# Kernel tuning notes

Hardware: AMD Instinct MI355X
Metric: run time of the kernel (lower is better)

Reference implementation:

```python
import jax, jax.numpy as jnp
from jax import lax
import numpy as np

D_MODEL = 1024
BATCH = 8
SEQ = 4096
DEPTH = 1

GRID_W = 64
CTX_LEN = 256
EPS = 1e-6
ROPE_THETA = 10000.0
V_HEAD_DIM = 128
QK_NOPE_DIM = 128
QK_ROPE_DIM = 64
Q_LORA_RANK = 256
KV_LORA_RANK = 256
MLA_HEADS = D_MODEL // (2 * V_HEAD_DIM)
MLA_WIDTH = MLA_HEADS * V_HEAD_DIM
QK_HEAD_DIM = QK_NOPE_DIM + QK_ROPE_DIM
Q_BLOCK = 128
HGRN_KEY_DIM = 128
HGRN_VAL_DIM = 128
HGRN_HEADS = D_MODEL // (2 * HGRN_VAL_DIM)
HGRN_WIDTH = HGRN_HEADS * HGRN_KEY_DIM
CHUNK = 64
MIX_WIDTH = MLA_WIDTH + HGRN_HEADS * HGRN_VAL_DIM
IN_SIZES = (Q_LORA_RANK, KV_LORA_RANK, QK_ROPE_DIM,
            HGRN_WIDTH, HGRN_WIDTH, HGRN_WIDTH, HGRN_WIDTH, HGRN_WIDTH)
IN_COLS = sum(IN_SIZES)
D_FF = -(-8 * D_MODEL // (3 * 256)) * 256


def rmsnorm(x, g):
    x32 = x.astype(jnp.float32)
    y = x32 * lax.rsqrt(jnp.mean(x32 * x32, axis=-1, keepdims=True) + EPS)
    return (y * g.astype(jnp.float32)).astype(x.dtype)


def modulate(h, shift, scale):
    return h * (1.0 + scale) + shift


def axial_rope_2d(n):
    rows = n // GRID_W
    row = jnp.broadcast_to(jnp.arange(rows)[:, None], (rows, GRID_W)).reshape(n)
    col = jnp.broadcast_to(jnp.arange(GRID_W)[None, :], (rows, GRID_W)).reshape(n)
    axis_dim = QK_ROPE_DIM // 2
    inv = 1.0 / (ROPE_THETA ** (jnp.arange(0, axis_dim, 2, dtype=jnp.float32) / axis_dim))
    ang = jnp.concatenate([row.astype(jnp.float32)[:, None] * inv,
                           col.astype(jnp.float32)[:, None] * inv], axis=-1)
    return jnp.cos(ang), jnp.sin(ang)


def apply_rope(x, cos, sin):
    if x.ndim == 4:
        cos, sin = cos[:, None, :], sin[:, None, :]
    nf = QK_ROPE_DIM // 4
    x32 = x.astype(jnp.float32)
    outs = []
    for a in range(2):
        xa = x32[..., a * 2 * nf:(a + 1) * 2 * nf]
        c, s = cos[..., a * nf:(a + 1) * nf], sin[..., a * nf:(a + 1) * nf]
        x1, x2 = xa[..., :nf], xa[..., nf:]
        outs.append(jnp.concatenate([x1 * c - x2 * s, x2 * c + x1 * s], axis=-1))
    return jnp.concatenate(outs, axis=-1).astype(x.dtype)


def attend_blocks(q, k, v):
    B, N, H, dq = q.shape
    nb = N // Q_BLOCK
    scale = 1.0 / float(np.sqrt(dq))
    qb = jnp.moveaxis(q.reshape(B, nb, Q_BLOCK, H, dq), 1, 0)

    def one(qblk):
        s = jnp.einsum('bqhd,bkhd->bhqk', qblk, k).astype(jnp.float32) * scale
        p = jax.nn.softmax(s, axis=-1).astype(v.dtype)
        return jnp.einsum('bhqk,bkhd->bqhd', p, v)

    o = lax.map(one, qb)
    return jnp.moveaxis(o, 0, 1).reshape(B, N, H, v.shape[-1])


def gla_chunked(q, k, v, log_f, s0):
    B, T, H, dk = q.shape
    dv = v.shape[-1]
    nc = T // CHUNK

    def to_chunks(t):
        return jnp.moveaxis(t.reshape(B, nc, CHUNK, H, t.shape[-1]), 1, 0)

    mask = jnp.tril(jnp.ones((CHUNK, CHUNK), dtype=bool))

    def step(S, inp):
        qc, kc, vc, gc = inp
        b = jnp.cumsum(gc, axis=1)
        b_ref = b[:, CHUNK // 2 - 1][:, None]
        b_last = b[:, -1]
        o_inter = jnp.einsum('bchk,bhkv->bchv', qc * jnp.exp(b), S)
        A = jnp.einsum('bthk,bshk->bhts', qc * jnp.exp(b - b_ref), kc * jnp.exp(b_ref - b))
        A = jnp.where(mask, A, 0.0)
        o_intra = jnp.einsum('bhts,bshv->bthv', A, vc)
        S_new = jnp.exp(b_last)[..., None] * S + jnp.einsum(
            'bshk,bshv->bhkv', kc * jnp.exp(b_last[:, None] - b), vc)
        return S_new, o_inter + o_intra

    s_fin, o = lax.scan(step, s0, (to_chunks(q), to_chunks(k), to_chunks(v), to_chunks(log_f)))
    return s_fin, jnp.moveaxis(o, 0, 1).reshape(B, T, H, dv)


def scan_direction(q, k, v, log_f, s0, reverse):
    if reverse:
        q, k, v, log_f = (jnp.flip(t, axis=1) for t in (q, k, v, log_f))
    s_fin, o = gla_chunked(q, k, v, log_f, s0)
    if reverse:
        o = jnp.flip(o, axis=1)
    return s_fin, o


def token_mixer(h_lat, h_ctx, cos, sin, layer, w_in, g_qn, w_uq, g_kvn, w_ukv,
                lb_fwd, lb_bwd, g_on, w_out, with_ctx_out):
    B, N, _ = h_lat.shape
    L = h_ctx.shape[1]
    offs = [int(v) for v in np.cumsum(IN_SIZES)[:-1]]
    cq_l, ckv_l, kpe_l, hq_l, hi_l, hg_l, ff_l, fb_l = jnp.split(h_lat @ w_in, offs, axis=-1)
    cq_c, ckv_c, kpe_c, hq_c, hi_c, hg_c, ff_c, fb_c = jnp.split(h_ctx @ w_in, offs, axis=-1)

    def mla_q(cq, n):
        q = (rmsnorm(cq, g_qn) @ w_uq).reshape(B, n, MLA_HEADS, QK_HEAD_DIM)
        return q[..., :QK_NOPE_DIM], q[..., QK_NOPE_DIM:]

    def mla_kv(ckv, n):
        kv = (rmsnorm(ckv, g_kvn) @ w_ukv).reshape(B, n, MLA_HEADS, QK_NOPE_DIM + V_HEAD_DIM)
        return kv[..., :QK_NOPE_DIM], kv[..., QK_NOPE_DIM:]

    def full_k(k_nope, k_pe, n):
        k_pe = jnp.broadcast_to(k_pe[:, :, None, :], (B, n, MLA_HEADS, QK_ROPE_DIM))
        return jnp.concatenate([k_nope, k_pe], axis=-1)

    qn_l, qr_l = mla_q(cq_l, N)
    q_lat = jnp.concatenate([qn_l, apply_rope(qr_l, cos, sin)], axis=-1)
    kn_l, v_l = mla_kv(ckv_l, N)
    k_lat = full_k(kn_l, apply_rope(kpe_l, cos, sin), N)
    kn_c, v_c = mla_kv(ckv_c, L)
    k_ctx = full_k(kn_c, kpe_c, L)
    K = jnp.concatenate([k_ctx, k_lat], axis=1)
    V = jnp.concatenate([v_c, v_l], axis=1)
    o_mla_lat = attend_blocks(q_lat, K, V).reshape(B, N, MLA_WIDTH)

    def heads(t, n):
        return t.astype(jnp.float32).reshape(B, n, HGRN_HEADS, HGRN_KEY_DIM)

    def gates(fraw, lb_tab, n):
        lb = jnp.cumsum(jax.nn.softmax(lb_tab.astype(jnp.float32), axis=0), axis=0)[layer]
        f = lb + (1.0 - lb) * jax.nn.sigmoid(fraw.astype(jnp.float32))
        return heads(1.0 - f, n), heads(jnp.log(f), n)

    s0 = jnp.zeros((B, HGRN_HEADS, HGRN_KEY_DIM, HGRN_VAL_DIM), jnp.float32)
    q_hl, v_hl = heads(hq_l, N), heads(hi_l, N)
    q_hc, v_hc = heads(hq_c, L), heads(hi_c, L)
    o_h_lat = 0.0
    o_h_ctx = 0.0
    for fr_l, fr_c, lb_tab, rev in ((ff_l, ff_c, lb_fwd, False), (fb_l, fb_c, lb_bwd, True)):
        k_c, lf_c = gates(fr_c, lb_tab, L)
        s_ctx, o_c = scan_direction(q_hc, k_c, v_hc, lf_c, s0, rev)
        k_l, lf_l = gates(fr_l, lb_tab, N)
        _, o_l = scan_direction(q_hl, k_l, v_hl, lf_l, s_ctx, rev)
        o_h_lat = o_h_lat + o_l
        o_h_ctx = o_h_ctx + o_c

    def hgrn_out(o, hg, n):
        o = rmsnorm(o, g_on).astype(hg.dtype).reshape(B, n, HGRN_HEADS * HGRN_VAL_DIM)
        return o * jax.nn.silu(hg)

    lat_out = jnp.concatenate([o_mla_lat, hgrn_out(o_h_lat, hg_l, N)], axis=-1) @ w_out
    if not with_ctx_out:
        return lat_out, None
    qn_c, qr_c = mla_q(cq_c, L)
    q_ctx = jnp.concatenate([qn_c, qr_c], axis=-1)
    o_mla_ctx = attend_blocks(q_ctx, k_ctx, v_c).reshape(B, L, MLA_WIDTH)
    ctx_out = jnp.concatenate([o_mla_ctx, hgrn_out(o_h_ctx, hg_c, L)], axis=-1) @ w_out
    return lat_out, ctx_out


def swiglu(h, w_gate, w_up, w_down):
    return (jax.nn.silu(h @ w_gate) * (h @ w_up)) @ w_down


def setup_inputs(seed: int = 0) -> dict:
    key = jax.random.key(seed)
    ks = jax.random.split(key, 24)

    def nrm(k, shape, scale):
        return jax.random.normal(k, shape, jnp.float32) * scale

    def gain(k, shape):
        return 1.0 + nrm(k, shape, 0.05)

    return {
        "x": nrm(ks[0], (BATCH, SEQ, D_MODEL), 1.0),
        "c": nrm(ks[1], (BATCH, D_MODEL), 1.0),
        "ctx": nrm(ks[2], (BATCH, CTX_LEN, D_MODEL), 1.0),
        "c_ctx": nrm(ks[3], (D_MODEL,), 1.0),
        "w_mod": nrm(ks[4], (DEPTH, D_MODEL, 6 * D_MODEL), 0.5 * D_MODEL ** -0.5),
        "b_mod": nrm(ks[5], (DEPTH, 6 * D_MODEL), 0.02),
        "g_norm_mix": gain(ks[6], (DEPTH, D_MODEL)),
        "g_norm_ffn": gain(ks[7], (DEPTH, D_MODEL)),
        "w_in": nrm(ks[8], (DEPTH, D_MODEL, IN_COLS), D_MODEL ** -0.5),
        "g_q_norm": gain(ks[9], (DEPTH, Q_LORA_RANK)),
        "w_uq": nrm(ks[10], (DEPTH, Q_LORA_RANK, MLA_HEADS * QK_HEAD_DIM), Q_LORA_RANK ** -0.5),
        "g_kv_norm": gain(ks[11], (DEPTH, KV_LORA_RANK)),
        "w_ukv": nrm(ks[12], (DEPTH, KV_LORA_RANK, MLA_HEADS * (QK_NOPE_DIM + V_HEAD_DIM)), KV_LORA_RANK ** -0.5),
        "lb_fwd": nrm(ks[13], (DEPTH + 1, HGRN_WIDTH), 0.1),
        "lb_bwd": nrm(ks[14], (DEPTH + 1, HGRN_WIDTH), 0.1),
        "g_hgrn_norm": gain(ks[15], (DEPTH, HGRN_VAL_DIM)),
        "w_out": nrm(ks[16], (DEPTH, MIX_WIDTH, D_MODEL), MIX_WIDTH ** -0.5),
        "w_gate": nrm(ks[17], (DEPTH, D_MODEL, D_FF), D_MODEL ** -0.5),
        "w_up": nrm(ks[18], (DEPTH, D_MODEL, D_FF), D_MODEL ** -0.5),
        "w_down": nrm(ks[19], (DEPTH, D_FF, D_MODEL), D_FF ** -0.5),
        "g_final": gain(ks[20], (D_MODEL,)),
    }


def reference(x, c, ctx, c_ctx, w_mod, b_mod, g_norm_mix, g_norm_ffn, w_in, g_q_norm, w_uq,
              g_kv_norm, w_ukv, lb_fwd, lb_bwd, g_hgrn_norm, w_out, w_gate, w_up, w_down, g_final):
    N = x.shape[1]
    cos, sin = axial_rope_2d(N)
    for layer in range(DEPTH):
        mod = jax.nn.silu(c) @ w_mod[layer] + b_mod[layer]
        sh1, sc1, gt1, sh2, sc2, gt2 = jnp.split(mod[:, None, :], 6, axis=-1)
        mod_c = jax.nn.silu(c_ctx) @ w_mod[layer] + b_mod[layer]
        csh1, csc1, cgt1, csh2, csc2, cgt2 = jnp.split(mod_c, 6, axis=-1)
        update_ctx = layer < DEPTH - 1

        h = modulate(rmsnorm(x, g_norm_mix[layer]), sh1, sc1)
        hc = modulate(rmsnorm(ctx, g_norm_mix[layer]), csh1, csc1)
        mix_lat, mix_ctx = token_mixer(h, hc, cos, sin, layer, w_in[layer], g_q_norm[layer],
                                       w_uq[layer], g_kv_norm[layer], w_ukv[layer],
                                       lb_fwd, lb_bwd, g_hgrn_norm[layer], w_out[layer], update_ctx)
        x = x + gt1 * mix_lat
        h2 = modulate(rmsnorm(x, g_norm_ffn[layer]), sh2, sc2)
        x = x + gt2 * swiglu(h2, w_gate[layer], w_up[layer], w_down[layer])
        if update_ctx:
            ctx = ctx + cgt1 * mix_ctx
            hc2 = modulate(rmsnorm(ctx, g_norm_ffn[layer]), csh2, csc2)
            ctx = ctx + cgt2 * swiglu(hc2, w_gate[layer], w_up[layer], w_down[layer])
    return rmsnorm(x, g_final)
```

## Files before the change

kernel.hip:

```cpp
#include <hip/hip_runtime.h>
#include <hip/hip_cooperative_groups.h>
#include <hip/hip_bf16.h>
#include <cstdio>
#include <cstdint>
namespace cg = cooperative_groups;
namespace pg8 {
#define PG8_LAS __attribute__((address_space(3)))
typedef unsigned short bf16_t;
typedef short bf16x8 __attribute__((ext_vector_type(8)));
typedef float f32x4 __attribute__((ext_vector_type(4)));
typedef unsigned u32x4 __attribute__((ext_vector_type(4)));
constexpr int BM = 256, BK = 64, HALF = 128, HTB = HALF * BK * 2  , STAGE_BYTES = 8 * HTB, NXCD = 8, WGM = 8;

__host__ __device__ __forceinline__ int lds_byte(int r, int c) { const int st = (r >> 4) * 2 + (c >> 5), rr = r & 15, cc = c & 31, ob = rr * 64 + cc * 2; return st * 1024 + (ob ^ (((ob >> 9) & 1) << 5)); }
__host__ __device__ __forceinline__ void stage_rc(int b, int& R, int& C) { const int st = b / 1024, sb = b % 1024, swz = sb ^ (((sb >> 9) & 1) << 5); R = (st >> 1) * 16 + swz / 64; C = (st & 1) * 32 + (swz % 64) / 2; }
__host__ __device__ __forceinline__ int perm32(int rho) { const int n = rho >> 4, i = rho & 15; return 8 * (i >> 2) + 4 * n + (i & 3); }

struct Unit { int pm, pn; };
struct Gemm { const bf16_t* A; const bf16_t* Bt; int M, N, K; };

struct StaticOrder {
    int nM, nN, nwg, G, c;
    __host__ __device__ void init(int M, int N, int G_, int c_) { nM = M / BM; nN = N / BM; nwg = nM * nN; G = G_; c = c_; }
    __host__ __device__ bool next(int i, Unit& u) const {
        const long L = (long)i * G + c; if (L >= nwg) return false;
        int wgid = (int)L; { const int q = nwg / NXCD, r = nwg % NXCD, xcd = wgid % NXCD, off = wgid / NXCD; wgid = (xcd < r ? xcd * (q + 1) : r * (q + 1) + (xcd - r) * q) + off; }
        const int nig = WGM * nN, gid = wgid / nig, fm = gid * WGM, gsz = (nM - fm) < WGM ? (nM - fm) : WGM;
        u.pm = fm + ((wgid % nig) % gsz); u.pn = (wgid % nig) / gsz; return true;
    }
    __device__ __forceinline__ void a_ready(const Unit&) const {}
    __device__ __forceinline__ void done(const Unit&) const {}
};

__device__ __forceinline__ unsigned cvt_pk_bf16(float lo, float hi) { unsigned r; asm volatile("v_cvt_pk_bf16_f32 %0, %1, %2" : "=v"(r) : "v"(lo), "v"(hi)); return r; }
typedef float f32x2 __attribute__((ext_vector_type(2)));
template <class Epi, class Sched, bool ALIGN_EPI = false, bool SP2 = false>
__device__ __forceinline__ void gemm_phase(PG8_LAS unsigned char* lds, const Gemm g, const Sched& S, const Epi& E) {
    const int tid = threadIdx.x, wid = __builtin_amdgcn_readfirstlane(tid >> 6), lane = tid & 63, wr = wid >> 2, wc = wid & 3, fr = lane & 15, fq = lane >> 4;
    const int K = g.K, nt = K / BK;
    unsigned voffA[2], voffB[2];
#pragma unroll
    for (int i = 0; i < 2; ++i) { int R, C; stage_rc(tid * 16 + i * 8192, R, C); const int Rb = Epi::PERM ? ((R & ~31) + perm32(R & 31)) : R;
        voffA[i] = (unsigned)(R * K + C) * 2u; voffB[i] = (unsigned)(Rb * K + C) * 2u; }
    const size_t kstep = (size_t)(BK * 2);
    const size_t hstep = (size_t)HALF * K * 2;
    const size_t tstep = 2 * hstep;
    const unsigned ldsw = (unsigned)wid * 1024u;
    const int aoff = lds_byte(wr * 64 + fr, fq * 8), boff = lds_byte(wc * 32 + fr, fq * 8);
#define PG8_SA(b, h) (((b) * 2 + (h)) * HTB)
#define PG8_SB(b, h) ((4 + (b) * 2 + (h)) * HTB)
#define PG8_STAGE(bufoff, gbase, voff) do { _Pragma("unroll") for (int _i = 0; _i < 2; ++_i) \
        __builtin_amdgcn_global_load_lds((const unsigned*)((const char*)(gbase) + (voff)[_i]), (PG8_LAS unsigned*)(lds + (bufoff) + ldsw + _i * 8192), 16, 0, 0); } while (0)
#define PG8_LDA(dst, b, h) do { _Pragma("unroll") for (int m = 0; m < 4; ++m) _Pragma("unroll") for (int k = 0; k < 2; ++k) dst[m][k] = *(const PG8_LAS bf16x8*)(lds + PG8_SA(b, h) + aoff + m * 2048 + k * 1024); } while (0)
#define PG8_LDB(dst, b, h) do { _Pragma("unroll") for (int n = 0; n < 2; ++n) _Pragma("unroll") for (int k = 0; k < 2; ++k) dst[n][k] = *(const PG8_LAS bf16x8*)(lds + PG8_SB(b, h) + boff + n * 2048 + k * 1024); } while (0)
#define PG8_MMA(ai, bj, At, Bt) do { __builtin_amdgcn_s_setprio(1); _Pragma("unroll") for (int m = 0; m < 4; ++m) _Pragma("unroll") for (int n = 0; n < 2; ++n) _Pragma("unroll") for (int k = 0; k < 2; ++k) \
        acc[ai][bj][m][n] = __builtin_amdgcn_mfma_f32_16x16x32_bf16(Bt[n][k], At[m][k], acc[ai][bj][m][n], 0, 0, 0); __builtin_amdgcn_s_setprio(0); } while (0)
#define PG8_WAIT_V(n) asm volatile("s_waitcnt vmcnt(" #n ")" ::: "memory")
#define PG8_WAIT_L(n) asm volatile("s_waitcnt lgkmcnt(" #n ")" ::: "memory")
#define PG8_BAR __builtin_amdgcn_s_barrier()
#define PG8_SCHED __builtin_amdgcn_sched_barrier(0)
    Unit cur, nxt; int ui = 0;
    if (!S.next(0, cur)) return;
    f32x4 acc[2][2][4][2];
#pragma unroll
    for (int a = 0; a < 2; ++a)
#pragma unroll
        for (int b = 0; b < 2; ++b)
#pragma unroll
            for (int m = 0; m < 4; ++m)
#pragma unroll
                for (int n = 0; n < 2; ++n) acc[a][b][m][n] = (f32x4){0.f, 0.f, 0.f, 0.f};
    bf16x8 At[4][2], B0[2][2], B1[2][2];
    const char* cA = (const char*)g.A + (size_t)cur.pm * tstep; const char* cB = (const char*)g.Bt + (size_t)cur.pn * tstep;
    S.a_ready(cur);
    if constexpr (SP2) {
        PG8_STAGE(PG8_SB(0, 0), cB, voffB); PG8_STAGE(PG8_SB(0, 1), cB + hstep, voffB); PG8_STAGE(PG8_SA(0, 0), cA, voffA); PG8_STAGE(PG8_SA(0, 1), cA + hstep, voffA);
        if (wr == 1) PG8_BAR;
        PG8_WAIT_V(2); PG8_BAR;
        PG8_STAGE(PG8_SB(1, 0), cB + kstep, voffB); PG8_STAGE(PG8_SA(1, 0), cA + kstep, voffA); PG8_STAGE(PG8_SB(1, 1), cB + hstep + kstep, voffB);
        PG8_WAIT_V(6); PG8_BAR;
    } else {
        PG8_STAGE(PG8_SB(0, 0), cB, voffB); PG8_STAGE(PG8_SA(0, 0), cA, voffA); PG8_STAGE(PG8_SB(0, 1), cB + hstep, voffB); PG8_STAGE(PG8_SA(0, 1), cA + hstep, voffA);
        if (wr == 1) PG8_BAR;
        PG8_WAIT_V(4); PG8_BAR;
        PG8_STAGE(PG8_SB(1, 0), cB + kstep, voffB); PG8_STAGE(PG8_SA(1, 0), cA + kstep, voffA); PG8_STAGE(PG8_SB(1, 1), cB + hstep + kstep, voffB);
        PG8_WAIT_V(6); PG8_BAR;
    }
    for (;;) {
        const bool has_next = S.next(ui + 1, nxt);
        const char* nA = has_next ? (const char*)g.A + (size_t)nxt.pm * tstep : cA; const char* nB = has_next ? (const char*)g.Bt + (size_t)nxt.pn * tstep : cB;
#pragma unroll 1
        for (int t = 0; t < nt; t += 2) {
            const bool last = (t == nt - 2);
            const char* a1 = cA + (size_t)(t + 1) * kstep;
            const char* a2 = last ? nA : cA + (size_t)(t + 2) * kstep; const char* b2 = last ? nB : cB + (size_t)(t + 2) * kstep;
            const char* a3 = a2 + kstep; const char* b3 = b2 + kstep;
            if (last && has_next) S.a_ready(nxt);
            if constexpr (SP2) {
            PG8_LDB(B0, 0, 0); PG8_LDB(B1, 0, 1); PG8_SCHED; PG8_LDA(At, 0, 0); PG8_STAGE(PG8_SA(1, 1), a1 + hstep, voffA);
            PG8_WAIT_V(8); PG8_WAIT_L(0); PG8_BAR; PG8_MMA(0, 0, At, B0); PG8_MMA(0, 1, At, B1); PG8_BAR; PG8_SCHED;
            PG8_LDA(At, 0, 1); PG8_STAGE(PG8_SB(0, 0), b2, voffB); PG8_STAGE(PG8_SB(0, 1), b2 + hstep, voffB); PG8_STAGE(PG8_SA(0, 0), a2, voffA);
            PG8_WAIT_V(8); PG8_WAIT_L(0); PG8_BAR; PG8_MMA(1, 0, At, B0); PG8_MMA(1, 1, At, B1); PG8_BAR; PG8_SCHED;
            PG8_LDB(B0, 1, 0); PG8_LDB(B1, 1, 1); PG8_SCHED; PG8_LDA(At, 1, 0); PG8_STAGE(PG8_SA(0, 1), a2 + hstep, voffA);
            PG8_WAIT_V(8); PG8_WAIT_L(0); PG8_BAR; PG8_MMA(0, 0, At, B0); PG8_MMA(0, 1, At, B1); PG8_BAR; PG8_SCHED;
            PG8_LDA(At, 1, 1); PG8_STAGE(PG8_SB(1, 0), b3, voffB); PG8_STAGE(PG8_SB(1, 1), b3 + hstep, voffB); PG8_STAGE(PG8_SA(1, 0), a3, voffA);
            PG8_WAIT_V(8); PG8_WAIT_L(0); PG8_BAR; PG8_MMA(1, 0, At, B0); PG8_MMA(1, 1, At, B1); PG8_BAR; PG8_SCHED;
            } else {
            PG8_LDB(B0, 0, 0); PG8_SCHED; PG8_LDA(At, 0, 0); PG8_STAGE(PG8_SA(1, 1), a1 + hstep, voffA);
            PG8_WAIT_L(8); PG8_BAR; PG8_WAIT_L(0); PG8_MMA(0, 0, At, B0); PG8_BAR; PG8_SCHED;
            PG8_LDB(B1, 0, 1); PG8_STAGE(PG8_SB(0, 0), b2, voffB);
            PG8_BAR; PG8_WAIT_L(0); PG8_MMA(0, 1, At, B1); PG8_BAR;
            PG8_LDA(At, 0, 1); PG8_STAGE(PG8_SA(0, 0), a2, voffA);
            PG8_BAR; PG8_WAIT_L(0); PG8_MMA(1, 0, At, B0); PG8_BAR; PG8_SCHED;
            PG8_STAGE(PG8_SB(0, 1), b2 + hstep, voffB);
            PG8_WAIT_V(6); PG8_BAR; PG8_MMA(1, 1, At, B1); PG8_BAR;
            PG8_LDB(B0, 1, 0); PG8_SCHED; PG8_LDA(At, 1, 0); PG8_STAGE(PG8_SA(0, 1), a2 + hstep, voffA);
            PG8_WAIT_L(8); PG8_BAR; PG8_WAIT_L(0); PG8_MMA(0, 0, At, B0); PG8_BAR; PG8_SCHED;
            PG8_LDB(B1, 1, 1); PG8_STAGE(PG8_SB(1, 0), b3, voffB);
            PG8_BAR; PG8_WAIT_L(0); PG8_MMA(0, 1, At, B1); PG8_BAR;
            PG8_LDA(At, 1, 1); PG8_STAGE(PG8_SA(1, 0), a3, voffA);
            PG8_BAR; PG8_WAIT_L(0); PG8_MMA(1, 0, At, B0); PG8_BAR; PG8_SCHED;
            PG8_STAGE(PG8_SB(1, 1), b3 + hstep, voffB);
            PG8_WAIT_V(6); PG8_BAR; PG8_MMA(1, 1, At, B1); PG8_BAR;
            }
        }
        if constexpr (ALIGN_EPI) { if (wr == 0) PG8_BAR; }
        if constexpr (!Epi::AFTER_DRAIN) { E(acc, cur, wr, wc, fr, fq); S.done(cur); }
        if (!has_next) break;
#pragma unroll
        for (int a = 0; a < 2; ++a)
#pragma unroll
            for (int b = 0; b < 2; ++b)
#pragma unroll
                for (int m = 0; m < 4; ++m)
#pragma unroll
                    for (int n = 0; n < 2; ++n) acc[a][b][m][n] = (f32x4){0.f, 0.f, 0.f, 0.f};
        cur = nxt; cA = nA; cB = nB; ++ui;
        if constexpr (ALIGN_EPI) { if (wr == 1) PG8_BAR; }
    }
    PG8_WAIT_V(0);
    if constexpr (!ALIGN_EPI) { if (wr == 0) PG8_BAR; }
    PG8_BAR;
    if constexpr (Epi::AFTER_DRAIN) { E.fused(acc, cur, wr, wc, fr, fq, lds, wid, lane); S.done(cur); }
#undef PG8_SA
#undef PG8_SB
#undef PG8_STAGE
#undef PG8_LDA
#undef PG8_LDB
#undef PG8_MMA
#undef PG8_WAIT_V
#undef PG8_WAIT_L
#undef PG8_BAR
#undef PG8_SCHED
}
}

#define LAS __attribute__((address_space(3)))
typedef unsigned short bf16_t;
typedef short bf16x8 __attribute__((ext_vector_type(8)));
typedef short s16x4 __attribute__((ext_vector_type(4)));
typedef float f32x4 __attribute__((ext_vector_type(4)));
typedef float f32x16 __attribute__((ext_vector_type(16)));
typedef unsigned u32x4 __attribute__((ext_vector_type(4)));
typedef unsigned u32x2 __attribute__((ext_vector_type(2)));

constexpr int NB = 8, SEQ = 4096, DM = 1024, CTXL = 256;
constexpr int ML = NB * SEQ, MC = NB * CTXL, MT = ML + MC;
constexpr int NIN = 3136, NINP = 3328, DFF = 2816, KVL = CTXL + SEQ;
constexpr int NCH = 68;
constexpr float EPS = 1e-6f;
constexpr size_t MiB = 1u << 20;
constexpr size_t WS_MOD = 0, WS_LBF = 256 * 1024, WS_LBB = 258 * 1024, WS_RCOS = 260 * 1024, WS_RSIN = 264 * 1024, WS_ROWSS = 512 * 1024;
constexpr size_t WS_WIN = 1 * MiB, WS_WUQ = 8 * MiB, WS_WUKV = 8 * MiB + 512 * 1024, WS_WOUT = 9 * MiB, WS_WGU = 11 * MiB, WS_WDN = 22 * MiB, WS_DG = 28 * MiB;
constexpr size_t WS_A = 32 * MiB;
constexpr size_t WS_CQ = 169 * MiB, WS_CKV = 186 * MiB, WS_HQ = 203 * MiB, WS_HI = 237 * MiB, WS_HG = 271 * MiB, WS_GF = 305 * MiB, WS_GB = 339 * MiB;
constexpr size_t WS_V = 373 * MiB, WS_MIX = 407 * MiB, WS_ACT = 169 * MiB, WS_RSSP = 471 * MiB, WS_END = 476 * MiB;
constexpr int LDS_BYTES = 147456;

__device__ __forceinline__ unsigned f2bf(float f) { unsigned u = __builtin_bit_cast(unsigned, f); return (u + 0x7fffu + ((u >> 16) & 1u)) >> 16; }
__device__ __forceinline__ float bf2f(unsigned h) { return __builtin_bit_cast(float, h << 16); }
typedef __bf16 bf16v2_t __attribute__((ext_vector_type(2)));
__device__ __forceinline__ unsigned pk2(float lo, float hi) { bf16v2_t v; v.x = (__bf16)lo; v.y = (__bf16)hi; return __builtin_bit_cast(unsigned, v); }
__device__ __forceinline__ float wave_sum(float v) {
#pragma unroll
    for (int o = 1; o < 64; o <<= 1) v += __shfl_xor(v, o);
    return v;
}
__device__ __forceinline__ float sigmoidf_(float x) { return 1.f / (1.f + __expf(-x)); }
#define LDS_WAIT() asm volatile("s_waitcnt lgkmcnt(0)" ::: "memory")

struct Args {
    const float *x, *c, *ctx, *c_ctx, *w_mod, *b_mod, *g_mix, *g_ffn, *w_in, *g_qn, *w_uq, *g_kvn, *w_ukv, *lb_fwd, *lb_bwd, *g_on, *w_out, *w_gate, *w_up, *w_down, *g_final;
    float* out; unsigned char* ws; int ph_lo, ph_hi;
};

__device__ __forceinline__ void p0_mod_item(const Args& a, char* ldsc, int item) {
    float* sl = (float*)ldsc;
    float* red = sl + 9216;
    const int tid = threadIdx.x, wave = tid >> 6, lane = tid & 63;
    for (int i = tid; i < 9216; i += 512) { const float v = (i < 8192) ? a.c[i] : a.c_ctx[i - 8192]; sl[i] = v * sigmoidf_(v); }
    __syncthreads();
    float acc[9];
#pragma unroll
    for (int r = 0; r < 9; ++r) acc[r] = 0.f;
    const float* wp = a.w_mod + (size_t)(wave * 128) * 6144 + item * 64 + lane;
#pragma unroll 4
    for (int k = 0; k < 128; ++k) {
        const float w = wp[(size_t)k * 6144];
#pragma unroll
        for (int r = 0; r < 9; ++r) acc[r] += sl[r * 1024 + wave * 128 + k] * w;
    }
#pragma unroll
    for (int r = 0; r < 9; ++r) red[(wave * 9 + r) * 64 + lane] = acc[r];
    __syncthreads();
    float* MOD = (float*)(a.ws + WS_MOD);
    for (int i = tid; i < 576; i += 512) {
        const int r = i >> 6, l = i & 63; float s = 0.f;
#pragma unroll
        for (int w = 0; w < 8; ++w) s += red[(w * 9 + r) * 64 + l];
        MOD[r * 6144 + item * 64 + l] = s + a.b_mod[item * 64 + l];
    }
    __syncthreads();
}
__device__ __forceinline__ void p0_transpose_item(const float* W, int N, bf16_t* WT, int Kd, int drow0, const float* kscale, float* scr, int k0, int n0, int lane) {
#pragma unroll 8
    for (int i = 0; i < 32; ++i) { const int kk = 2 * i + (lane >> 5); float v = W[(size_t)(k0 + kk) * N + n0 + (lane & 31)]; if (kscale) v *= kscale[k0 + kk]; scr[kk * 33 + (lane & 31)] = v; }
    LDS_WAIT(); asm volatile("" ::: "memory");
    const int c = lane & 7;
#pragma unroll
    for (int j = 0; j < 4; ++j) { const int n = (lane >> 3) + 8 * j; const float* s = scr + (8 * c) * 33 + n;
        u32x4 o; o.x = pk2(s[0 * 33], s[1 * 33]); o.y = pk2(s[2 * 33], s[3 * 33]); o.z = pk2(s[4 * 33], s[5 * 33]); o.w = pk2(s[6 * 33], s[7 * 33]);
        *(u32x4*)(WT + (size_t)(drow0 + n) * Kd + k0 + 8 * c) = o; }
    LDS_WAIT(); asm volatile("" ::: "memory");
}
__device__ __forceinline__ void p0_prologue(const Args& a, char* ldsc, int G) {
    const int tid = threadIdx.x, wave = tid >> 6, lane = tid & 63;
    unsigned char* ws = a.ws;
    if (blockIdx.x < 96) p0_mod_item(a, ldsc, blockIdx.x);
    if ((int)blockIdx.x == G - 1) {
        float* LBF = (float*)(ws + WS_LBF); float* LBB = (float*)(ws + WS_LBB);
        LBF[tid] = 1.f / (1.f + __expf(a.lb_fwd[512 + tid] - a.lb_fwd[tid]));
        LBB[tid] = 1.f / (1.f + __expf(a.lb_bwd[512 + tid] - a.lb_bwd[tid]));
        float* RC = (float*)(ws + WS_RCOS); float* RS = (float*)(ws + WS_RSIN);
        for (int i = tid; i < 1024; i += 512) {
            const int pos = i >> 4, fi = i & 15;
            const float inv = exp2f(-(float)fi * (13.287712379549449f / 16.f));
            const float ang = (float)pos * inv;
            const float kq = rintf(ang * 0.15915494309189535f);
            float r = fmaf(-kq, 6.28125f, ang); r = fmaf(-kq, 0.0019353071795864769f, r);
            RC[i] = __cosf(r); RS[i] = __sinf(r);
        }
    }
    { u32x4* pz = (u32x4*)(ws + WS_WIN + (size_t)NIN * 1024 * 2); const u32x4 z = {0u, 0u, 0u, 0u};
      for (int i = blockIdx.x * 512 + tid; i < (NINP - NIN) * 1024 * 2 / 16; i += G * 512) pz[i] = z; }
    float* scr = (float*)(ldsc + wave * 16384);
    const int gw = blockIdx.x * 8 + wave, NGW = G * 8;
    constexpr int I_IN = 16 * 98, I_UQ = 4 * 24, I_UKV = 4 * 32, I_OUT = 16 * 32, I_G = 16 * 88, I_DN = 44 * 32;
    constexpr int NITEMS = I_IN + I_UQ + I_UKV + I_OUT + 2 * I_G + I_DN;
    for (int it = gw; it < NITEMS; it += NGW) {
        int r = it;
        if (r < I_IN) { const int kb = r / 98, nb = r % 98; p0_transpose_item(a.w_in, NIN, (bf16_t*)(ws + WS_WIN), 1024, 32 * nb, nullptr, scr, 64 * kb, 32 * nb, lane); continue; } r -= I_IN;
        if (r < I_UQ) { const int kb = r / 24, nb = r % 24; p0_transpose_item(a.w_uq, 768, (bf16_t*)(ws + WS_WUQ), 256, 32 * nb, a.g_qn, scr, 64 * kb, 32 * nb, lane); continue; } r -= I_UQ;
        if (r < I_UKV) { const int kb = r / 32, nb = r % 32; p0_transpose_item(a.w_ukv, 1024, (bf16_t*)(ws + WS_WUKV), 256, 32 * nb, a.g_kvn, scr, 64 * kb, 32 * nb, lane); continue; } r -= I_UKV;
        if (r < I_OUT) { const int kb = r / 32, nb = r % 32; p0_transpose_item(a.w_out, 1024, (bf16_t*)(ws + WS_WOUT), 1024, 32 * nb, nullptr, scr, 64 * kb, 32 * nb, lane); continue; } r -= I_OUT;
        if (r < 2 * I_G) { const int up = r >= I_G; if (up) r -= I_G; const int kb = r / 88, nb = r % 88, n0 = 32 * nb;
            const int drow = (n0 >> 7) * 256 + (n0 & 127) + (up ? 128 : 0);
            p0_transpose_item(up ? a.w_up : a.w_gate, DFF, (bf16_t*)(ws + WS_WGU), 1024, drow, nullptr, scr, 64 * kb, n0, lane); continue; } r -= 2 * I_G;
        { const int kb = r / 32, nb = r % 32; p0_transpose_item(a.w_down, 1024, (bf16_t*)(ws + WS_WDN), DFF, 32 * nb, nullptr, scr, 64 * kb, 32 * nb, lane); }
    }
}

__device__ __forceinline__ void row_norm_mod_bf16(const float* src, const float* g, const float* sh, const float* sc, bf16_t* dst, int lane) {
    const f32x4* xr = (const f32x4*)src + lane;
    f32x4 v[4]; float s = 0.f;
#pragma unroll
    for (int j = 0; j < 4; ++j) { v[j] = xr[64 * j]; s += (v[j].x * v[j].x + v[j].y * v[j].y) + (v[j].z * v[j].z + v[j].w * v[j].w); }
    const float rstd = rsqrtf(wave_sum(s) * (1.f / 1024.f) + EPS);
    u32x2* o8 = (u32x2*)dst + lane;
#pragma unroll
    for (int j = 0; j < 4; ++j) {
        const f32x4 gg = ((const f32x4*)g)[lane + 64 * j], s1 = ((const f32x4*)sc)[lane + 64 * j], s0 = ((const f32x4*)sh)[lane + 64 * j];
        const f32x4 y = v[j] * rstd * gg * (s1 + 1.f) + s0;
        u32x2 w; w.x = pk2(y.x, y.y); w.y = pk2(y.z, y.w); o8[64 * j] = w;
    }
}
__device__ __forceinline__ void row_norm_f32(float* row, const float* g, int lane) {
    f32x4* xr = (f32x4*)row + lane;
    f32x4 v[4]; float s = 0.f;
#pragma unroll
    for (int j = 0; j < 4; ++j) { v[j] = xr[64 * j]; s += (v[j].x * v[j].x + v[j].y * v[j].y) + (v[j].z * v[j].z + v[j].w * v[j].w); }
    const float rstd = rsqrtf(wave_sum(s) * (1.f / 1024.f) + EPS);
#pragma unroll
    for (int j = 0; j < 4; ++j) { f32x4 o = v[j] * rstd * ((const f32x4*)g)[lane + 64 * j];
#ifdef SANITIZE
        o.x = __builtin_isfinite(o.x) ? o.x : 1000.f; o.y = __builtin_isfinite(o.y) ? o.y : 1000.f; o.z = __builtin_isfinite(o.z) ? o.z : 1000.f; o.w = __builtin_isfinite(o.w) ? o.w : 1000.f;
#endif
        xr[64 * j] = o; }
}

__device__ __forceinline__ void rope8(float (&v)[8], int fq, const float* rc, const float* rs, int pos, bool apply) {
    const int ib = pos * 16 + 8 * (fq & 1);
#pragma unroll
    for (int e = 0; e < 8; ++e) {
        const float partner = __shfl_xor(v[e], 32);
        const float cs = rc[ib + e], sn = rs[ib + e];
        const float r = (fq < 2) ? (v[e] * cs - partner * sn) : (v[e] * cs + partner * sn);
        v[e] = apply ? r : v[e];
    }
}
__device__ __forceinline__ u32x4 pack8(const float (&v)[8]) { u32x4 w; w.x = pk2(v[0], v[1]); w.y = pk2(v[2], v[3]); w.z = pk2(v[4], v[5]); w.w = pk2(v[6], v[7]); return w; }

struct EpiInProj {
    static constexpr bool PERM = true, AFTER_DRAIN = false;
    unsigned char* ws; bf16_t* Kb;
    __device__ __forceinline__ void operator()(const pg8::f32x4 (&acc)[2][2][4][2], const pg8::Unit& u, int wr, int wc, int fr, int fq) const {
        float* RSS = (float*)(ws + WS_RSSP); const float* RC = (const float*)(ws + WS_RCOS); const float* RS = (const float*)(ws + WS_RSIN);
#pragma unroll
        for (int bj = 0; bj < 2; ++bj) {
            const int cbase = u.pn * 256 + bj * 128 + wc * 32;
            if (cbase >= NIN) continue;
            const int c0 = cbase + 8 * fq;
#pragma unroll
            for (int ai = 0; ai < 2; ++ai)
#pragma unroll
                for (int m = 0; m < 4; ++m) {
                    const int row = u.pm * 256 + ai * 128 + wr * 64 + m * 16 + fr;
                    float v[8];
#pragma unroll
                    for (int e = 0; e < 4; ++e) { v[e] = acc[ai][bj][m][0][e]; v[4 + e] = acc[ai][bj][m][1][e]; }
// ... 327 lines not shown
        acc0 = __builtin_amdgcn_mfma_f32_32x32x16_bf16(af, b0, acc0, 0, 0, 0);
        acc1 = __builtin_amdgcn_mfma_f32_32x32x16_bf16(af, b1, acc1, 0, 0, 0);
    }
    bf16_t* Lt = (bf16_t*)(a.ws + WS_A) + slot * 16384;
#pragma unroll
    for (int rg = 0; rg < 4; ++rg) {
        const int k4 = 32 * kb + 8 * rg + 4 * hi;
        u32x2 w0, w1; w0.x = pk2(acc0[4 * rg], acc0[4 * rg + 1]); w0.y = pk2(acc0[4 * rg + 2], acc0[4 * rg + 3]);
        w1.x = pk2(acc1[4 * rg], acc1[4 * rg + 1]); w1.y = pk2(acc1[4 * rg + 2], acc1[4 * rg + 3]);
#ifdef EXPT1
        w0.x = 0x3f803f80u; w0.y = 0x3f803f80u; w1.x = 0x3f803f80u; w1.y = 0x3f803f80u;
#endif
        *(u32x2*)(Lt + (size_t)(32 * vb0 + r32) * 128 + k4) = w0;
        *(u32x2*)(Lt + (size_t)(32 * (vb0 + 1) + r32) * 128 + k4) = w1;
    }
    __syncthreads();
}
__device__ __forceinline__ void hgrn_passB(const Args& a, int G) {
    bf16_t* LS = (bf16_t*)(a.ws + WS_A); const float* DG = (const float*)(a.ws + WS_DG);
    for (int it = blockIdx.x * 512 + threadIdx.x; it < 64 * 2048; it += G * 512) {
        const int dbh = it >> 11, e8 = it & 2047, k0 = (e8 & 15) * 8;
        bf16_t* base = LS + (size_t)dbh * NCH * 16384 + e8 * 8; const float* dp = DG + (size_t)dbh * NCH * 128 + k0;
        float S[8];
#pragma unroll
        for (int e = 0; e < 8; ++e) S[e] = 0.f;
#pragma unroll 4
        for (int p = 0; p < NCH; ++p) {
            const u32x4 L = *(const u32x4*)(base + (size_t)p * 16384);
            const f32x4 d0 = *(const f32x4*)(dp + p * 128), d1 = *(const f32x4*)(dp + p * 128 + 4);
            if (p >= 4) { u32x4 w; w.x = pk2(S[0], S[1]); w.y = pk2(S[2], S[3]); w.z = pk2(S[4], S[5]); w.w = pk2(S[6], S[7]); *(u32x4*)(base + (size_t)p * 16384) = w; }
            S[0] = d0.x * S[0] + bf2f(L.x & 0xffffu); S[1] = d0.y * S[1] + bf2f(L.x >> 16);
            S[2] = d0.z * S[2] + bf2f(L.y & 0xffffu); S[3] = d0.w * S[3] + bf2f(L.y >> 16);
            S[4] = d1.x * S[4] + bf2f(L.z & 0xffffu); S[5] = d1.y * S[5] + bf2f(L.z >> 16);
            S[6] = d1.z * S[6] + bf2f(L.w & 0xffffu); S[7] = d1.w * S[7] + bf2f(L.w >> 16);
        }
    }
}
__device__ __forceinline__ void hgrn_passC(const Args& a, char* lds, int item) {
    const int tid = threadIdx.x, wave = tid >> 6, lane = tid & 63, r32 = lane & 31, hi = lane >> 5;
    const int bh = item >> 6, lc = item & 63, b = bh >> 2, h = bh & 3;
    const int row0 = b * SEQ + 64 * lc;
    char* St = lds; char* Qd = lds + 34816; char* Qd2 = lds + 52224; char* Kd2 = lds + 69632; char* Vt = lds + 87040; char* Bs = lds + 105472;
    float* qt = (float*)(lds + 138240); float* brefs = (float*)(lds + 140288);
    const int k = tid & 127, qd = tid >> 7;
    {
        const bf16_t* Vp = (const bf16_t*)(a.ws + WS_HI) + (size_t)row0 * 512 + h * 128;
        unsigned vw[8];
#pragma unroll
        for (int i = 0; i < 8; ++i) vw[i] = (unsigned)Vp[(size_t)(16 * qd + 2 * i) * 512 + k] | ((unsigned)Vp[(size_t)(16 * qd + 2 * i + 1) * 512 + k] << 16);
        *(u32x4*)(Vt + k * 144 + qd * 32) = (u32x4){vw[0], vw[1], vw[2], vw[3]}; *(u32x4*)(Vt + k * 144 + qd * 32 + 16) = (u32x4){vw[4], vw[5], vw[6], vw[7]};
    }
    const int rb = wave >> 2, cb = wave & 3;
    f32x16 o = {};
#pragma unroll 1
    for (int dir = 0; dir < 2; ++dir) {
        const int p = dir ? 4 + 63 - lc : 4 + lc;
        const size_t slot = (size_t)(dir * 32 + bh) * NCH + p;
        {
            const u32x4* Sg = (const u32x4*)((const bf16_t*)(a.ws + WS_A) + slot * 16384);
#pragma unroll
            for (int i = 0; i < 4; ++i) { const int id = tid + 512 * i; *(u32x4*)(St + (id >> 4) * 272 + (id & 15) * 16) = Sg[id]; }
        }
        const _Float16* G = (const _Float16*)(a.ws + (dir ? WS_GB : WS_GF)) + (size_t)row0 * 512 + h * 128;
        {
            float gv[16], bl[16], tot, bref;
            hgrn_cumsum(G, k, qd, dir, qt, gv, bl, tot, bref);
#pragma unroll
            for (int i = 0; i < 16; ++i) ((float*)Bs)[(16 * qd + i) * 128 + k] = bl[i];
            if (qd == 0) brefs[k] = bref;
        }
        __syncthreads();
        {
            const int tok = tid >> 3, ks = (tid & 7) * 16;
            typedef _Float16 h8 __attribute__((ext_vector_type(8)));
            const h8 g0 = *(const h8*)(G + (size_t)tok * 512 + ks), g1 = *(const h8*)(G + (size_t)tok * 512 + ks + 8);
            const bf16_t* Qp = (const bf16_t*)(a.ws + WS_HQ) + (size_t)(row0 + tok) * 512 + h * 128 + ks;
            const u32x4 q0 = *(const u32x4*)Qp, q1 = *(const u32x4*)(Qp + 8);
            float qd_[16], qd2_[16], kd2_[16];
#pragma unroll
            for (int e = 0; e < 16; ++e) {
                const float g = e < 8 ? (float)g0[e & 7] : (float)g1[e & 7];
                const unsigned qw = e < 8 ? q0[(e & 7) >> 1] : q1[(e & 7) >> 1];
                const float q = bf2f((e & 1) ? (qw >> 16) : (qw & 0xffffu));
                const float bb = ((const float*)Bs)[tok * 128 + ks + e], d = bb - brefs[ks + e];
                qd_[e] = q * __expf(bb); qd2_[e] = q * __expf(d); kd2_[e] = (1.f - __expf(g)) * __expf(-d);
            }
#pragma unroll
            for (int hlf = 0; hlf < 2; ++hlf) {
                u32x4 w;
                w.x = pk2(qd_[8 * hlf + 0], qd_[8 * hlf + 1]); w.y = pk2(qd_[8 * hlf + 2], qd_[8 * hlf + 3]); w.z = pk2(qd_[8 * hlf + 4], qd_[8 * hlf + 5]); w.w = pk2(qd_[8 * hlf + 6], qd_[8 * hlf + 7]);
                *(u32x4*)(Qd + tok * 272 + ks * 2 + hlf * 16) = w;
                w.x = pk2(qd2_[8 * hlf + 0], qd2_[8 * hlf + 1]); w.y = pk2(qd2_[8 * hlf + 2], qd2_[8 * hlf + 3]); w.z = pk2(qd2_[8 * hlf + 4], qd2_[8 * hlf + 5]); w.w = pk2(qd2_[8 * hlf + 6], qd2_[8 * hlf + 7]);
                *(u32x4*)(Qd2 + tok * 272 + ks * 2 + hlf * 16) = w;
                w.x = pk2(kd2_[8 * hlf + 0], kd2_[8 * hlf + 1]); w.y = pk2(kd2_[8 * hlf + 2], kd2_[8 * hlf + 3]); w.z = pk2(kd2_[8 * hlf + 4], kd2_[8 * hlf + 5]); w.w = pk2(kd2_[8 * hlf + 6], kd2_[8 * hlf + 7]);
                *(u32x4*)(Kd2 + tok * 272 + ks * 2 + hlf * 16) = w;
            }
        }
        __syncthreads();
        const int tr = (wave & 3) >> 1, tc = wave & 1;
        f32x16 pacc = {};
#pragma unroll
        for (int kk = 0; kk < 8; ++kk) {
            const bf16x8 af = *(const bf16x8*)(Qd + (32 * rb + r32) * 272 + kk * 32 + hi * 16);
            const bf16x8 bf = *(const bf16x8*)(St + (32 * cb + r32) * 272 + kk * 32 + hi * 16);
            o = __builtin_amdgcn_mfma_f32_32x32x16_bf16(af, bf, o, 0, 0, 0);
            const bf16x8 a2 = *(const bf16x8*)(Qd2 + (32 * tr + r32) * 272 + kk * 32 + hi * 16);
            const bf16x8 b2 = *(const bf16x8*)(Kd2 + (32 * tc + r32) * 272 + kk * 32 + hi * 16);
            pacc = __builtin_amdgcn_mfma_f32_32x32x16_bf16(a2, b2, pacc, 0, 0, 0);
        }
        if (wave < 4) {
#pragma unroll
            for (int r = 0; r < 16; ++r) {
                const int t = 32 * tr + att::crow(r, hi), s = 32 * tc + r32;
                const bool keep = dir ? (s >= t) : (s <= t);
                *(bf16_t*)(Bs + t * 144 + s * 2) = (bf16_t)f2bf(keep ? pacc[r] : 0.f);
            }
        }
        __syncthreads();
#pragma unroll
        for (int ks = 0; ks < 4; ++ks) {
            const bf16x8 af = *(const bf16x8*)(Bs + (32 * rb + r32) * 144 + ks * 32 + hi * 16);
            const bf16x8 bf = *(const bf16x8*)(Vt + (32 * cb + r32) * 144 + ks * 32 + hi * 16);
            o = __builtin_amdgcn_mfma_f32_32x32x16_bf16(af, bf, o, 0, 0, 0);
        }
        __syncthreads();
    }
#pragma unroll
    for (int r = 0; r < 16; ++r) ((float*)Bs)[(32 * rb + att::crow(r, hi)) * 128 + 32 * cb + r32] = o[r];
    __syncthreads();
    {
        const int tok = tid >> 3, vs = (tid & 7) * 16;
        float ov[16]; float ss = 0.f;
#pragma unroll
        for (int e = 0; e < 16; ++e) { ov[e] = ((const float*)Bs)[tok * 128 + vs + e]; ss += ov[e] * ov[e]; }
        ss += __shfl_xor(ss, 1); ss += __shfl_xor(ss, 2); ss += __shfl_xor(ss, 4);
        const float rstd = rsqrtf(ss * (1.f / 128.f) + EPS);
        const bf16_t* Hg = (const bf16_t*)(a.ws + WS_HG) + (size_t)(row0 + tok) * 512 + h * 128 + vs;
        const u32x4 h0 = *(const u32x4*)Hg, h1 = *(const u32x4*)(Hg + 8);
        float res[16];
#pragma unroll
        for (int e = 0; e < 16; ++e) {
            const unsigned hw = e < 8 ? h0[(e & 7) >> 1] : h1[(e & 7) >> 1];
            const float hg = bf2f((e & 1) ? (hw >> 16) : (hw & 0xffffu));
            res[e] = ov[e] * rstd * a.g_on[vs + e] * (hg * sigmoidf_(hg));
        }
        bf16_t* Mx = (bf16_t*)(a.ws + WS_MIX) + (size_t)(row0 + tok) * 1024 + 512 + h * 128 + vs;
        u32x4 w;
        w.x = pk2(res[0], res[1]); w.y = pk2(res[2], res[3]); w.z = pk2(res[4], res[5]); w.w = pk2(res[6], res[7]); *(u32x4*)Mx = w;
        w.x = pk2(res[8], res[9]); w.y = pk2(res[10], res[11]); w.z = pk2(res[12], res[13]); w.w = pk2(res[14], res[15]); *(u32x4*)(Mx + 8) = w;
    }
    __syncthreads();
}

__global__ void __launch_bounds__(512, 2) fwd_megakernel(Args a) {
    extern __shared__ __attribute__((aligned(16))) unsigned char lds[];
    cg::grid_group grid = cg::this_grid();
    const int tid = threadIdx.x, wave = __builtin_amdgcn_readfirstlane(tid >> 6), lane = tid & 63;
    const int G = gridDim.x;
    unsigned char* ws = a.ws;
    LAS unsigned char* ldsl = (LAS unsigned char*)lds;
    char* ldsc = (char*)lds;
    const int lo = a.ph_lo, hi = a.ph_hi;
#ifndef SKIPMASK
#define SKIPMASK 0
#endif
#ifndef REPMASK
#define REPMASK 0
#endif
#define REPN(k) (((REPMASK >> (k)) & 1) ? 2 : 1)
#define IN(k) (!((SKIPMASK >> (k)) & 1) && lo <= (k) && (k) < hi)
#define SEAM(k) do { if (lo <= (k) && (k) + 1 < hi) { grid.sync(); } } while (0)
    float* MOD = (float*)(ws + WS_MOD);
    float* RSS = (float*)(ws + WS_RSSP);
    const float* RC = (const float*)(ws + WS_RCOS); const float* RS = (const float*)(ws + WS_RSIN);
    bf16_t* Hb = (bf16_t*)(ws + WS_A);
    bf16_t* Qb = (bf16_t*)a.out;
    bf16_t* Kb = (bf16_t*)((char*)a.out + 48 * MiB);
    bf16_t* Vb = (bf16_t*)(ws + WS_V);
    bf16_t* MIX = (bf16_t*)(ws + WS_MIX);
    const int gw = blockIdx.x * 8 + wave, NGW = G * 8;

    if (IN(0)) { p0_prologue(a, ldsc, G); }
    SEAM(0);
    if (IN(1)) {
        for (int r = gw; r < MT; r += NGW) {
            const bool lat = r < ML; const float* src = lat ? a.x + (size_t)r * 1024 : a.ctx + (size_t)(r - ML) * 1024;
            const float* md = MOD + (size_t)(lat ? (r >> 12) : 8) * 6144;
            row_norm_mod_bf16(src, a.g_mix, md, md + 1024, Hb + (size_t)r * 1024, lane);
        }
    }
#ifdef ZERO_MIX
    if (IN(1)) { u32x4* mz = (u32x4*)(ws + WS_MIX); const u32x4 z = {0u, 0u, 0u, 0u}; for (size_t i = (size_t)blockIdx.x * 512 + tid; i < (size_t)ML * 1024 * 2 / 16; i += (size_t)G * 512) mz[i] = z; }
#endif
    SEAM(1);
    if (IN(2)) {
        pg8::Gemm g{Hb, (const bf16_t*)(ws + WS_WIN), MT, NINP, 1024}; pg8::StaticOrder S; S.init(MT, NINP, G, (int)blockIdx.x);
        EpiInProj E{ws, Kb};
        pg8::gemm_phase<EpiInProj, pg8::StaticOrder, true, true>(ldsl, g, S, E);
    }
    SEAM(2);
    if (IN(3)) {
#ifndef SKIP3A
        { pg8::Gemm g{(const bf16_t*)(ws + WS_CQ), (const bf16_t*)(ws + WS_WUQ), ML, 768, 256}; pg8::StaticOrder S; S.init(ML, 768, G, (int)blockIdx.x);
          EpiQ E{Qb, RSS, RC, RS};
          pg8::gemm_phase<EpiQ, pg8::StaticOrder, true, true>(ldsl, g, S, E); }
#endif
#ifndef SKIP3B
        { pg8::Gemm g{(const bf16_t*)(ws + WS_CKV), (const bf16_t*)(ws + WS_WUKV), MT, 1024, 256}; pg8::StaticOrder S; S.init(MT, 1024, G, (int)blockIdx.x);
          EpiKV E{Kb, Vb, RSS};
          pg8::gemm_phase<EpiKV, pg8::StaticOrder, true, true>(ldsl, g, S, E); }
#endif
#ifndef SKIP3C
        for (int it = blockIdx.x; it < 2 * 32 * NCH; it += G) hgrn_passA(a, ldsc, it);
#endif
    }
#ifdef EXPJ
    if (IN(3)) {
        const u32x4* srcA = (const u32x4*)(ws + EXPJ_A); const u32x4* srcB = (const u32x4*)(ws + EXPJ_B); u32x4* dst = (u32x4*)MIX;
        for (size_t i = (size_t)blockIdx.x * 512 + tid; i < (size_t)ML * 64; i += (size_t)G * 512) { const size_t r = i >> 6, c = i & 63; dst[r * 128 + c] = srcA[r * 64 + c]; dst[r * 128 + 64 + c] = srcB[r * 64 + c]; }
    }
#endif
    SEAM(3);
    if (IN(4)) { hgrn_passB(a, G); }
    SEAM(4);
    if (IN(5)) {
#ifndef SKIP5A
        for (int u = blockIdx.x; u < 512; u += G) {
            int bh, qb;
            if (G == 256) { const int xcd = blockIdx.x & 7, cu = blockIdx.x >> 3, i = u >> 8; bh = xcd * 4 + i * 2 + (cu >> 4); qb = cu & 15; }
            else { bh = u >> 4; qb = u & 15; }
            const int b = bh >> 2, h = bh & 3;
            att::attn_body(Qb + ((size_t)bh * SEQ + qb * 256) * 192, Kb + (size_t)bh * KVL * 192, Vb + (size_t)bh * KVL * 128,
                           MIX + ((size_t)b * SEQ + qb * 256) * 1024 + h * 128, KVL, ldsc);
        }
#endif
#ifndef SKIP5B
        for (int it = blockIdx.x; it < 2048; it += G) hgrn_passC(a, ldsc, it);
#endif
    }
#ifdef EXPM
    if (IN(5)) { const u32x4* src = (const u32x4*)(ws + WS_A); u32x4* dst = (u32x4*)MIX;
        for (size_t i = (size_t)blockIdx.x * 512 + tid; i < (size_t)ML * 128; i += (size_t)G * 512) dst[i] = src[i]; }
#endif
    SEAM(5);
    if (IN(6)) {
        pg8::Gemm g{MIX, (const bf16_t*)(ws + WS_WOUT), ML, 1024, 1024}; pg8::StaticOrder S; S.init(ML, 1024, G, (int)blockIdx.x);
        EpiRes E{a.x, a.out, MOD + 2048};
        pg8::gemm_phase<EpiRes, pg8::StaticOrder, true, true>(ldsl, g, S, E);
    }
    SEAM(6);
    if (IN(7)) {
        for (int r = gw; r < ML; r += NGW) {
            const float* md = MOD + (size_t)(r >> 12) * 6144;
            row_norm_mod_bf16(a.out + (size_t)r * 1024, a.g_ffn, md + 3072, md + 4096, Hb + (size_t)r * 1024, lane);
        }
    }
    SEAM(7);
    if (IN(8)) {
        pg8::Gemm g{Hb, (const bf16_t*)(ws + WS_WGU), ML, 2 * DFF, 1024}; pg8::StaticOrder S; S.init(ML, 2 * DFF, G, (int)blockIdx.x);
        EpiSwiglu E{(bf16_t*)(ws + WS_ACT)};
        pg8::gemm_phase<EpiSwiglu, pg8::StaticOrder, true, true>(ldsl, g, S, E);
    }
    SEAM(8);
    if (IN(9)) {
        pg8::Gemm g{(const bf16_t*)(ws + WS_ACT), (const bf16_t*)(ws + WS_WDN), ML, 1024, DFF}; pg8::StaticOrder S; S.init(ML, 1024, G, (int)blockIdx.x);
        EpiRes E{a.out, a.out, MOD + 5120};
        pg8::gemm_phase<EpiRes, pg8::StaticOrder, true, true>(ldsl, g, S, E);
    }
    SEAM(9);
    if (IN(10)) {
        for (int r = gw; r < ML; r += NGW) row_norm_f32(a.out + (size_t)r * 1024, a.g_final, lane);
    }
#undef IN
#undef SEAM
}

#ifndef PROBE_REPS
#define PROBE_REPS 1
#endif
#ifndef MK_PER_PHASE
#define MK_PER_PHASE 0
#endif
extern "C" void kernel_launch(void* const* d_in, const int* in_sizes, int n_in, void* d_out, int out_size, void* d_ws, size_t ws_size, hipStream_t stream) {
    static int grid = 0;
    if (grid == 0) {
        if (n_in != 21 || out_size != ML * DM || ws_size < WS_END) { fprintf(stderr, "kernel_launch: unexpected shapes (n_in %d out %d ws %zu)\n", n_in, out_size, ws_size); grid = -1; return; }
        int dev = 0, cus = 0, per_cu = 0;
        hipGetDevice(&dev); hipDeviceGetAttribute(&cus, hipDeviceAttributeMultiprocessorCount, dev);
        if (hipFuncSetAttribute((const void*)fwd_megakernel, hipFuncAttributeMaxDynamicSharedMemorySize, LDS_BYTES) != hipSuccess) { fprintf(stderr, "kernel_launch: hipFuncSetAttribute failed\n"); grid = -1; return; }
        if (hipOccupancyMaxActiveBlocksPerMultiprocessor(&per_cu, (const void*)fwd_megakernel, 512, LDS_BYTES) != hipSuccess || per_cu < 1) { fprintf(stderr, "kernel_launch: occupancy query says %d\n", per_cu); per_cu = 1; }
        (void)hipGetLastError();
        grid = cus * 1;
        fprintf(stderr, "kernel_launch: grid %d (per_cu %d)\n", grid, per_cu);
    }
    if (grid < 0) return;
    Args a{};
    const float** ap = (const float**)&a;
    for (int i = 0; i < 21; ++i) ap[i] = (const float*)d_in[i];
    a.out = (float*)d_out; a.ws = (unsigned char*)d_ws;
#if MK_PER_PHASE
    for (int ph = 0; ph < 11; ++ph) {
        a.ph_lo = ph; a.ph_hi = ph + 1;
        hipLaunchKernelGGL(fwd_megakernel, dim3(grid), dim3(512), LDS_BYTES, stream, a);
    }
#else
#ifdef PROBE_PHASE
    for (int pr_ = 0; pr_ < PROBE_REPS; ++pr_) { a.ph_lo = PROBE_PHASE; a.ph_hi = PROBE_PHASE + 1; hipLaunchKernelGGL(fwd_megakernel, dim3(grid), dim3(512), LDS_BYTES, stream, a); }
#endif
    a.ph_lo = 0; a.ph_hi = 11;
    void* args[] = {&a};
    hipError_t e = hipLaunchCooperativeKernel((const void*)fwd_megakernel, dim3(grid), dim3(512), args, LDS_BYTES, stream);
    if (e != hipSuccess) fprintf(stderr, "cooperative launch failed: %s (grid %d)\n", hipGetErrorString(e), grid);
#endif
}
```

Before: 2.107 ms.

## Replace cooperative grid.sync with hierarchical per-XCD atomic barrier

Replaces grid.sync at all phase seams except the first with a custom two-level barrier. Blocks first count arrivals per XCD, and one leader per XCD then meets the others at a top-level counter. This aims to cut cross-die atomic traffic and barrier latency. It adds a workspace region reset by a memset before every launch, spin loops with a timeout escape, and some risk of incorrect memory ordering or deadlock. It also adds probe-only code paths behind macros.

```diff
diff --git a/kernel.hip b/kernel.hip
--- a/kernel.hip
+++ b/kernel.hip
@@ -174,7 +174,7 @@
 constexpr size_t WS_WIN = 1 * MiB, WS_WUQ = 8 * MiB, WS_WUKV = 8 * MiB + 512 * 1024, WS_WOUT = 9 * MiB, WS_WGU = 11 * MiB, WS_WDN = 22 * MiB, WS_DG = 28 * MiB;
 constexpr size_t WS_A = 32 * MiB;
 constexpr size_t WS_CQ = 169 * MiB, WS_CKV = 186 * MiB, WS_HQ = 203 * MiB, WS_HI = 237 * MiB, WS_HG = 271 * MiB, WS_GF = 305 * MiB, WS_GB = 339 * MiB;
-constexpr size_t WS_V = 373 * MiB, WS_MIX = 407 * MiB, WS_ACT = 169 * MiB, WS_RSSP = 471 * MiB, WS_END = 476 * MiB;
+constexpr size_t WS_V = 373 * MiB, WS_MIX = 407 * MiB, WS_ACT = 169 * MiB, WS_RSSP = 471 * MiB, WS_BAR = 480 * MiB, WS_END = 481 * MiB;
 constexpr int LDS_BYTES = 147456;
 
 __device__ __forceinline__ unsigned f2bf(float f) { unsigned u = __builtin_bit_cast(unsigned, f); return (u + 0x7fffu + ((u >> 16) & 1u)) >> 16; }
@@ -808,6 +808,74 @@
     __syncthreads();
 }
 
+#define XB_TMO      128
+#define XB_XCNT(j)  (256  + 64 * (j))
+#define XB_XSUB(j)  (1280 + 64 * (j))
+#define XB_XGEN(j)  (2304 + 64 * (j))
+#define XB_TOP      3328
+#define XB_TOPGEN   3392
+#define XCD_BAR_WORDS 3456
+#define XB_SPIN_CAP (1u << 18)
+
+__device__ __forceinline__ unsigned xb_ld(unsigned* p)              { return __hip_atomic_load(p, __ATOMIC_RELAXED, __HIP_MEMORY_SCOPE_AGENT); }
+__device__ __forceinline__ unsigned xb_add(unsigned* p, unsigned v) { return __hip_atomic_fetch_add(p, v, __ATOMIC_RELAXED, __HIP_MEMORY_SCOPE_AGENT); }
+__device__ __forceinline__ unsigned xb_xcc_id() { return (unsigned)__builtin_amdgcn_s_getreg((3 << 11) | 20) & 0xFu; }
+#define XB_SPIN(cond, bar) do { unsigned _sp = 0; while (cond) { __builtin_amdgcn_s_sleep(1); \
+    if ((++_sp & 255u) == 0u) { if (xb_ld(&(bar)[XB_TMO])) break; if (_sp > XB_SPIN_CAP) { atomicAdd(&(bar)[XB_TMO], 1u); break; } } } } while (0)
+
+struct XcdBarrier {
+    unsigned* bar; unsigned x;
+    volatile LAS unsigned* st;
+};
+
+__device__ __forceinline__ XcdBarrier xcd_barrier_post(unsigned* bar, volatile LAS unsigned* st) {
+    XcdBarrier b; b.bar = bar; b.x = xb_xcc_id(); b.st = st;
+    if (threadIdx.x == 0) (void)xb_add(&bar[XB_XCNT(b.x)], 1u);
+    return b;
+}
+__device__ __forceinline__ void xcd_barrier_complete(unsigned* bar, unsigned x, unsigned& nloc, unsigned& nx) {
+    const unsigned G = gridDim.x * gridDim.y * gridDim.z;
+    unsigned sum, cnt, mine, sp = 0u;
+    for (;;) {
+        sum = 0u; cnt = 0u; mine = 0u;
+#pragma unroll
+        for (unsigned j = 0; j < 16; ++j) { const unsigned c = xb_ld(&bar[XB_XCNT(j)]); sum += c; cnt += (c > 0u) ? 1u : 0u; mine = (j == x) ? c : mine; }
+        if (sum == G) break;
+        __builtin_amdgcn_s_sleep(1);
+        if ((++sp & 255u) == 0u) { if (xb_ld(&bar[XB_TMO])) break; if (sp > XB_SPIN_CAP) { atomicAdd(&bar[XB_TMO], 1u); break; } }
+    }
+    nloc = mine > 0u ? mine : 1u; nx = cnt > 0u ? cnt : 1u;
+}
+
+__device__ __forceinline__ void xcd_barrier(const XcdBarrier& b) {
+    asm volatile("s_waitcnt vmcnt(0)" ::: "memory");
+    __syncthreads();
+    if (threadIdx.x == 0) {
+        unsigned* bar = b.bar;
+        __builtin_amdgcn_s_waitcnt(0);
+        unsigned nloc = b.st[0], nx = b.st[1];
+        if (nloc == 0u) { xcd_barrier_complete(bar, b.x, nloc, nx); b.st[0] = nloc; b.st[1] = nx; }
+        const unsigned old = xb_add(&bar[XB_XSUB(b.x)], 1u);
+        const unsigned gen = old / nloc;
+        if (old + 1u == (gen + 1u) * nloc) {
+            __builtin_amdgcn_fence(__ATOMIC_RELEASE, "agent");
+            asm volatile("s_waitcnt vmcnt(0)" ::: "memory");
+            const unsigned og = xb_add(&bar[XB_TOP], 1u);
+            const unsigned tg = og / nx;
+            if (og + 1u == (tg + 1u) * nx) xb_add(&bar[XB_TOPGEN], 1u);
+            else XB_SPIN(xb_ld(&bar[XB_TOPGEN]) == tg, bar);
+            __builtin_amdgcn_fence(__ATOMIC_ACQUIRE, "agent");
+            xb_add(&bar[XB_XGEN(b.x)], 1u);
+            asm volatile("s_waitcnt vmcnt(0)" ::: "memory");
+        } else {
+            XB_SPIN(xb_ld(&bar[XB_XGEN(b.x)]) == gen, bar);
+            __builtin_amdgcn_fence(__ATOMIC_ACQUIRE, "agent");
+            asm volatile("s_waitcnt vmcnt(0)" ::: "memory");
+        }
+    }
+    __syncthreads();
+}
+
 __global__ void __launch_bounds__(512, 2) fwd_megakernel(Args a) {
     extern __shared__ __attribute__((aligned(16))) unsigned char lds[];
     cg::grid_group grid = cg::this_grid();
@@ -825,7 +893,12 @@
 #endif
 #define REPN(k) (((REPMASK >> (k)) & 1) ? 2 : 1)
 #define IN(k) (!((SKIPMASK >> (k)) & 1) && lo <= (k) && (k) < hi)
-#define SEAM(k) do { if (lo <= (k) && (k) + 1 < hi) { grid.sync(); } } while (0)
+#define SEAM(k) do { if (lo <= (k) && (k) + 1 < hi) { if ((k) == 0) grid.sync(); else xcd_barrier(xbar); } } while (0)
+    volatile LAS unsigned* xst = (volatile LAS unsigned*)(ldsl + LDS_BYTES - 16);
+    if (tid < 4) xst[tid] = 0u;
+    __syncthreads();
+    XcdBarrier xbar; xbar.bar = (unsigned*)(ws + WS_BAR); xbar.x = 0; xbar.st = xst;
+    if (hi - lo > 1) xbar = xcd_barrier_post((unsigned*)(ws + WS_BAR), xst);
     float* MOD = (float*)(ws + WS_MOD);
     float* RSS = (float*)(ws + WS_RSSP);
     const float* RC = (const float*)(ws + WS_RCOS); const float* RS = (const float*)(ws + WS_RSIN);
@@ -927,6 +1000,23 @@
     if (IN(10)) {
         for (int r = gw; r < ML; r += NGW) row_norm_f32(a.out + (size_t)r * 1024, a.g_final, lane);
     }
+#ifdef EXTRA_SYNCS
+    if (hi - lo > 5) { for (int i_ = 0; i_ < EXTRA_SYNCS; ++i_) grid.sync(); }
+#endif
+#ifdef PROBE_PHASE
+    if (a.ph_lo == 11) {
+        for (int u = blockIdx.x; u < 512; u += G) {
+            int bh, qb;
+            if (G == 256) { const int xcd = blockIdx.x & 7, cu = blockIdx.x >> 3, i = u >> 8; bh = xcd * 4 + i * 2 + (cu >> 4); qb = cu & 15; }
+            else { bh = u >> 4; qb = u & 15; }
+            const int b = bh >> 2, h = bh & 3;
+            att::attn_body(Qb + ((size_t)bh * SEQ + qb * 256) * 192, Kb + (size_t)bh * KVL * 192, Vb + (size_t)bh * KVL * 128,
+                           MIX + ((size_t)b * SEQ + qb * 256) * 1024 + h * 128, KVL, ldsc);
+        }
+    }
+    if (a.ph_lo == 12) { for (int it = blockIdx.x; it < 2048; it += G) hgrn_passC(a, ldsc, it); }
+    if (a.ph_lo == 13) { for (int it = blockIdx.x; it < 2 * 32 * NCH; it += G) hgrn_passA(a, ldsc, it); }
+#endif
 #undef IN
 #undef SEAM
 }
@@ -950,6 +1040,7 @@
         fprintf(stderr, "kernel_launch: grid %d (per_cu %d)\n", grid, per_cu);
     }
     if (grid < 0) return;
+    (void)hipMemsetAsync((char*)d_ws + WS_BAR, 0, 16384, stream);
     Args a{};
     const float** ap = (const float**)&a;
     for (int i = 0; i < 21; ++i) ap[i] = (const float*)d_in[i];
```

New measurement: 1.931 ms. 8.3% less time.
